# Optimization experiments

Hardware: AMD Instinct MI355X
Metric: run time of the kernel (lower is better)

## Reference

```python
"""Bidirectional hybrid encoder trunk: DEPTH post-norm (DeepNorm) layers, each one parallel mixer sub-layer.

Each layer runs three token mixers in parallel on the same normalised stream x (B, S, D).
  A: 2-D neighbourhood attention on a (ROWS x GRID_W) token grid with a learned 2-D relative position bias.
  B: grouped-query attention with per-head RMS-normed q/k and 2-D axial rotary (row / column), no mask.
  C: chunked gMLP spatial gating u * (W_s LN(v) + b) with a full (bidirectional) 128x128 W_s per channel group.
One combined input projection feeds all three mixers, their SiLU gate paths and the merge gates.
Each branch output is multiplied by SiLU(z_branch), projected to D_MODEL, weighted by a per-channel
sigmoid gate from the input, and the branches are summed. One output projection follows.
Residual: x <- LayerNorm(alpha * x + sublayer(x)) with alpha = (2*DEPTH)^(1/4).
Inputs: x (BATCH, SEQ, D_MODEL) float32 plus per-layer parameters stacked on a leading DEPTH axis.
Output: (BATCH, SEQ, D_MODEL).
"""
import jax, jax.numpy as jnp
from jax import lax

D_MODEL = 1024
BATCH = 8
SEQ = 2048
DEPTH = 2

GRID_W = 64
HEAD_DIM = 64
NA_HEADS = D_MODEL // 128
NA_WIDTH = NA_HEADS * HEAD_DIM
NA_KH_MAX = 8
NA_KW = 16
GQA_HEADS = D_MODEL // 128
GQA_KV_HEADS = max(1, GQA_HEADS // 4)
GQA_WIDTH = GQA_HEADS * HEAD_DIM
GQA_KV_WIDTH = GQA_KV_HEADS * HEAD_DIM
Q_BLOCK = 128
ROPE_THETA = 10000.0
ROPE_AXIS_DIM = HEAD_DIM // 2
SG_WIDTH = D_MODEL // 2
SG_GROUPS = SG_WIDTH // HEAD_DIM
SG_CHUNK = 128
N_BRANCH = 3
LN_EPS = 1e-5
RMS_EPS = 1e-6
DEEPNORM_ALPHA = (2.0 * DEPTH) ** 0.25
DEEPNORM_BETA = (8.0 * DEPTH) ** -0.25
IN_SPLITS = (NA_WIDTH, NA_WIDTH, NA_WIDTH, NA_WIDTH,
             GQA_WIDTH, GQA_KV_WIDTH, GQA_KV_WIDTH, GQA_WIDTH,
             SG_WIDTH, SG_WIDTH, SG_WIDTH,
             N_BRANCH * D_MODEL)
IN_WIDTH = 4 * NA_WIDTH + 2 * GQA_WIDTH + 2 * GQA_KV_WIDTH + 3 * SG_WIDTH + N_BRANCH * D_MODEL


def _split_points():
    pts, acc = [], 0
    for w in IN_SPLITS[:-1]:
        acc += w
        pts.append(acc)
    return pts


def layer_norm(x, g, b):
    xf = x.astype(jnp.float32)
    mu = jnp.mean(xf, axis=-1, keepdims=True)
    var = jnp.mean(jnp.square(xf - mu), axis=-1, keepdims=True)
    return ((xf - mu) * lax.rsqrt(var + LN_EPS)).astype(x.dtype) * g + b


def rms_norm(x, g):
    xf = x.astype(jnp.float32)
    ms = jnp.mean(jnp.square(xf), axis=-1, keepdims=True)
    return (xf * lax.rsqrt(ms + RMS_EPS)).astype(x.dtype) * g


def axial_rope_tables(s):
    t = jnp.arange(s)
    row = (t // GRID_W).astype(jnp.float32)
    col = (t % GRID_W).astype(jnp.float32)
    freqs = ROPE_THETA ** (-jnp.arange(0, ROPE_AXIS_DIM, 2, dtype=jnp.float32) / ROPE_AXIS_DIM)
    ang = jnp.concatenate([row[:, None] * freqs, col[:, None] * freqs], axis=-1)
    return jnp.cos(ang), jnp.sin(ang)


def apply_rope(x, cos, sin):
    xf = x.astype(jnp.float32).reshape(*x.shape[:-1], HEAD_DIM // 2, 2)
    x0, x1 = xf[..., 0], xf[..., 1]
    c = cos[None, :, None, :]
    s = sin[None, :, None, :]
    out = jnp.stack([x0 * c - x1 * s, x0 * s + x1 * c], axis=-1)
    return out.reshape(x.shape).astype(x.dtype)


def neighbourhood_attention(q, k, v, rpb):
    b, s, h, dh = q.shape
    rows = s // GRID_W
    kh = min(NA_KH_MAX, rows)
    r = jnp.arange(rows)
    row_start = jnp.clip(r - kh // 2, 0, rows - kh)
    key_rows = row_start[:, None] + jnp.arange(kh)[None, :]
    c = jnp.arange(GRID_W)
    col_start = jnp.clip(c - NA_KW // 2, 0, GRID_W - NA_KW)
    col_valid = (c[None, :] >= col_start[:, None]) & (c[None, :] < col_start[:, None] + NA_KW)
    qg = q.reshape(b, rows, GRID_W, h, dh)
    kg = k.reshape(b, rows, GRID_W, h, dh)[:, key_rows]
    vg = v.reshape(b, rows, GRID_W, h, dh)[:, key_rows]
    scores = jnp.einsum('brqhd,brjkhd->bhrqjk', qg, kg).astype(jnp.float32) * (dh ** -0.5)
    row_off = key_rows - r[:, None] + (NA_KH_MAX - 1)
    col_off = jnp.clip(c[None, :] - c[:, None] + (NA_KW - 1), 0, 2 * NA_KW - 2)
    bias = rpb[:, row_off[:, None, :, None], col_off[None, :, None, :]]
    scores = scores + bias.astype(jnp.float32)
    scores = jnp.where(col_valid[:, None, :], scores, jnp.float32(-1e30))
    shp = scores.shape
    p = jax.nn.softmax(scores.reshape(b, h, rows, GRID_W, kh * GRID_W), axis=-1)
    p = p.reshape(shp).astype(v.dtype)
    out = jnp.einsum('bhrqjk,brjkhd->brqhd', p, vg)
    return out.reshape(b, s, h * dh)


def gqa_attention(q, k, v):
    b, s, hq, dh = q.shape
    hkv = k.shape[2]
    grp = hq // hkv
    nblk = s // Q_BLOCK
    qb = q.reshape(b, nblk, Q_BLOCK, hkv, grp, dh).transpose(1, 0, 2, 3, 4, 5)
    scale = dh ** -0.5

    def block(qi):
        sc = jnp.einsum('bqkgd,bskd->bkgqs', qi, k).astype(jnp.float32) * scale
        p = jax.nn.softmax(sc, axis=-1).astype(v.dtype)
        return jnp.einsum('bkgqs,bskd->bqkgd', p, v)

    out = lax.map(block, qb)
    return out.transpose(1, 0, 2, 3, 4, 5).reshape(b, s, hq * dh)


def spatial_gating(u, v, ln_g, ln_b, w_s, b_s):
    b, s, wc = u.shape
    vn = layer_norm(v, ln_g, ln_b)
    vc = vn.reshape(b, s // SG_CHUNK, SG_CHUNK, SG_GROUPS, wc // SG_GROUPS)
    mixed = jnp.einsum('gmn,bcngd->bcmgd', w_s, vc) + b_s.T[None, None, :, :, None]
    return u * mixed.reshape(b, s, wc)


def hybrid_layer(x, w_in, b_in, na_rpb, q_norm_g, k_norm_g, sg_ln_g, sg_ln_b, sg_w, sg_b,
                 w_br_a, w_br_b, w_br_c, w_out, b_out, ln_g, ln_b, rope_cos, rope_sin):
    b, s, d = x.shape
    hcat = x @ w_in + b_in
    (na_q, na_k, na_v, na_z, gq_q, gq_k, gq_v, gq_z,
     sg_u, sg_v, sg_z, gates) = jnp.split(hcat, _split_points(), axis=-1)

    y_a = neighbourhood_attention(na_q.reshape(b, s, NA_HEADS, HEAD_DIM),
                                  na_k.reshape(b, s, NA_HEADS, HEAD_DIM),
                                  na_v.reshape(b, s, NA_HEADS, HEAD_DIM), na_rpb)
    p_a = (y_a * jax.nn.silu(na_z)) @ w_br_a

    q = apply_rope(rms_norm(gq_q.reshape(b, s, GQA_HEADS, HEAD_DIM), q_norm_g), rope_cos, rope_sin)
    k = apply_rope(rms_norm(gq_k.reshape(b, s, GQA_KV_HEADS, HEAD_DIM), k_norm_g), rope_cos, rope_sin)
    y_b = gqa_attention(q, k, gq_v.reshape(b, s, GQA_KV_HEADS, HEAD_DIM))
    p_b = (y_b * jax.nn.silu(gq_z)) @ w_br_b

    y_c = spatial_gating(sg_u, sg_v, sg_ln_g, sg_ln_b, sg_w, sg_b)
    p_c = (y_c * jax.nn.silu(sg_z)) @ w_br_c

    g = jax.nn.sigmoid(gates.reshape(b, s, N_BRANCH, d))
    merged = g[:, :, 0] * p_a + g[:, :, 1] * p_b + g[:, :, 2] * p_c
    sub = merged @ w_out + b_out
    return layer_norm(DEEPNORM_ALPHA * x + sub, ln_g, ln_b)


def setup_inputs(seed: int = 0) -> dict:
    key = jax.random.key(seed)
    ks = jax.random.split(key, 20)
    L, D = DEPTH, D_MODEL

    def nrm(k, shape, scale):
        return jax.random.normal(k, shape, jnp.float32) * scale

    return {
        "x": nrm(ks[0], (BATCH, SEQ, D), 1.0),
        "ln_in_g": 1.0 + nrm(ks[1], (D,), 0.02),
        "ln_in_b": nrm(ks[2], (D,), 0.02),
        "w_in": nrm(ks[3], (L, D, IN_WIDTH), D ** -0.5),
        "b_in": nrm(ks[4], (L, IN_WIDTH), 0.02),
        "na_rpb": nrm(ks[5], (L, NA_HEADS, 2 * NA_KH_MAX - 1, 2 * NA_KW - 1), 0.1),
        "q_norm_g": 1.0 + nrm(ks[6], (L, HEAD_DIM), 0.02),
        "k_norm_g": 1.0 + nrm(ks[7], (L, HEAD_DIM), 0.02),
        "sg_ln_g": 1.0 + nrm(ks[8], (L, SG_WIDTH), 0.02),
        "sg_ln_b": nrm(ks[9], (L, SG_WIDTH), 0.02),
        "sg_w": nrm(ks[10], (L, SG_GROUPS, SG_CHUNK, SG_CHUNK), SG_CHUNK ** -0.5),
        "sg_b": 1.0 + nrm(ks[11], (L, SG_GROUPS, SG_CHUNK), 0.02),
        "w_br_a": nrm(ks[12], (L, NA_WIDTH, D), NA_WIDTH ** -0.5),
        "w_br_b": nrm(ks[13], (L, GQA_WIDTH, D), GQA_WIDTH ** -0.5),
        "w_br_c": nrm(ks[14], (L, SG_WIDTH, D), SG_WIDTH ** -0.5),
        "w_out": nrm(ks[15], (L, D, D), (D ** -0.5) * DEEPNORM_BETA),
        "b_out": nrm(ks[16], (L, D), 0.02),
        "ln_post_g": 1.0 + nrm(ks[17], (L, D), 0.02),
        "ln_post_b": nrm(ks[18], (L, D), 0.02),
    }


def reference(x, ln_in_g, ln_in_b, w_in, b_in, na_rpb, q_norm_g, k_norm_g, sg_ln_g, sg_ln_b,
              sg_w, sg_b, w_br_a, w_br_b, w_br_c, w_out, b_out, ln_post_g, ln_post_b):
    s = x.shape[1]
    rope_cos, rope_sin = axial_rope_tables(s)
    h = layer_norm(x, ln_in_g, ln_in_b)
    for l in range(DEPTH):
        h = hybrid_layer(h, w_in[l], b_in[l], na_rpb[l], q_norm_g[l], k_norm_g[l],
                         sg_ln_g[l], sg_ln_b[l], sg_w[l], sg_b[l],
                         w_br_a[l], w_br_b[l], w_br_c[l], w_out[l], b_out[l],
                         ln_post_g[l], ln_post_b[l], rope_cos, rope_sin)
    return h
```

## Files before the change

kernel.hip:

```cpp
#include <hip/hip_runtime.h>
#include <hip/hip_cooperative_groups.h>
#include <cstdio>
#include <cstdint>
namespace cg = cooperative_groups;
namespace pg8 {
#define PG8_LAS __attribute__((address_space(3)))
typedef unsigned short bf16_t;
typedef short bf16x8 __attribute__((ext_vector_type(8)));
typedef float f32x4 __attribute__((ext_vector_type(4)));
typedef unsigned u32x4 __attribute__((ext_vector_type(4)));
constexpr int BM = 256, BK = 64, HALF = 128, HTB = HALF * BK * 2  , STAGE_BYTES = 8 * HTB, NXCD = 8, WGM = 8;

__host__ __device__ __forceinline__ int lds_byte(int r, int c) { const int st = (r >> 4) * 2 + (c >> 5), rr = r & 15, cc = c & 31, ob = rr * 64 + cc * 2; return st * 1024 + (ob ^ (((ob >> 9) & 1) << 5)); }
__host__ __device__ __forceinline__ void stage_rc(int b, int& R, int& C) { const int st = b / 1024, sb = b % 1024, swz = sb ^ (((sb >> 9) & 1) << 5); R = (st >> 1) * 16 + swz / 64; C = (st & 1) * 32 + (swz % 64) / 2; }
__host__ __device__ __forceinline__ int perm32(int rho) { const int n = rho >> 4, i = rho & 15; return 8 * (i >> 2) + 4 * n + (i & 3); }

struct Unit { int pm, pn; };
struct Gemm { const bf16_t* A; const bf16_t* Bt; int M, N, K, lda, ldb; };

struct StaticOrder {
    int nM, nN, nwg, G, c;
    __host__ __device__ void init(int M, int N, int G_, int c_) { nM = M / BM; nN = N / BM; nwg = nM * nN; G = G_; c = c_; }
    __host__ __device__ bool next(int i, Unit& u) const {
        const long L = (long)i * G + c; if (L >= nwg) return false;
        int wgid = (int)L; { const int q = nwg / NXCD, r = nwg % NXCD, xcd = wgid % NXCD, off = wgid / NXCD; wgid = (xcd < r ? xcd * (q + 1) : r * (q + 1) + (xcd - r) * q) + off; }
        const int nig = WGM * nN, gid = wgid / nig, fm = gid * WGM, gsz = (nM - fm) < WGM ? (nM - fm) : WGM;
        u.pm = fm + ((wgid % nig) % gsz); u.pn = (wgid % nig) / gsz; return true;
    }
    __device__ __forceinline__ void a_ready(const Unit&) const {}
    __device__ __forceinline__ void done(const Unit&) const {}
};

__device__ __forceinline__ unsigned cvt_pk_bf16(float lo, float hi) { unsigned r; asm volatile("v_cvt_pk_bf16_f32 %0, %1, %2" : "=v"(r) : "v"(lo), "v"(hi)); return r; }
__device__ __forceinline__ float bf_lo(unsigned w) { return __uint_as_float(w << 16); }
__device__ __forceinline__ float bf_hi(unsigned w) { return __uint_as_float(w & 0xffff0000u); }
constexpr float LOG2E = 1.4426950408889634f;
constexpr float C2 = 0.125f * LOG2E;
__device__ __forceinline__ float sigmoid_f(float x) { return __builtin_amdgcn_rcpf(1.0f + __builtin_amdgcn_exp2f(-x * LOG2E)); }

struct EpiIn {
    static constexpr bool PERM = true, AFTER_DRAIN = false, MIDHOOK = false;
    bf16_t* QU; bf16_t* REST; bf16_t* G; const float* biasv; const float* qg; const float* kg; int vt0;
    __device__ __forceinline__ void operator()(const f32x4 (&acc)[2][2][4][2], const Unit& u, int wr, int wc, int fr, int fq) const {
        const int vt = u.pn + vt0;
        const int vc0 = vt * 256 + wc * 64 + fq * 8;
        bf16_t* dst; int pitch, dcol;
        if (vt < 6) { dst = QU; pitch = 1536; dcol = vc0; } else if (vt < 19) { dst = REST; pitch = 3328; dcol = vc0 - 1536; } else { dst = G; pitch = 3072; dcol = vc0 - 4864; }
        int type = 0; float sc = 1.f; const float* ng = qg;
        if (vt < 2) sc = C2;
        else if (vt < 4) { type = 3; sc = C2; }
        else if (vt == 10 || vt == 11 || vt == 13 || vt == 14 || vt == 17 || vt == 18) type = 1;
        else if (vt == 12) { if (wc < 2) { type = 3; ng = kg; } }
        else if (vt >= 19) type = 2;
        f32x4 bv[2][2];
#pragma unroll
        for (int bj = 0; bj < 2; ++bj)
#pragma unroll
            for (int n = 0; n < 2; ++n) bv[bj][n] = *(const f32x4*)(biasv + vc0 + bj * 32 + 4 * n);
        const int row0 = u.pm * BM + wr * 64 + fr;
        if (type == 3) {
#pragma unroll
            for (int ai = 0; ai < 2; ++ai)
#pragma unroll
                for (int m = 0; m < 4; ++m) {
                    asm volatile("" ::: "memory");
                    int fqo = fq; asm volatile("" : "+v"(fqo));
                    const float* bp = biasv + vt * 256 + wc * 64 + fqo * 8; const float* gp = ng + fqo * 8;
                    const int row = row0 + ai * HALF + m * 16; const int s = row & 2047; const float pr = (float)(s >> 6), pc = (float)(s & 63);
                    float ss = 0.f;
#pragma unroll
                    for (int bj = 0; bj < 2; ++bj)
#pragma unroll
                        for (int n = 0; n < 2; ++n) { const f32x4 v = acc[ai][bj][m][n] + *(const f32x4*)(bp + bj * 32 + 4 * n); ss += (v[0] * v[0] + v[1] * v[1]) + (v[2] * v[2] + v[3] * v[3]); }
                    ss += __shfl_xor(ss, 16); ss += __shfl_xor(ss, 32);
                    const float rs = __builtin_amdgcn_rsqf(ss * (1.0f / 64.0f) + 1e-6f);
                    bf16_t* rowp = dst + (size_t)row * pitch + dcol;
#pragma unroll
                    for (int bj = 0; bj < 2; ++bj) { const float pos = bj ? pc : pr; u32x4 w;
#pragma unroll
                        for (int n = 0; n < 2; ++n) { const f32x4 v = (acc[ai][bj][m][n] + *(const f32x4*)(bp + bj * 32 + 4 * n)) * rs * *(const f32x4*)(gp + bj * 32 + 4 * n);
#pragma unroll
                            for (int h = 0; h < 2; ++h) { const float fr_ = __builtin_amdgcn_exp2f(-(float)(4 * fqo + 2 * n + h) * 0.8304820237218407f) * 0.15915494309189535f;
                                const float ang = pos * fr_; const float c = __builtin_amdgcn_cosf(ang), sn = __builtin_amdgcn_sinf(ang);
                                w[2 * n + h] = cvt_pk_bf16((v[2 * h] * c - v[2 * h + 1] * sn) * sc, (v[2 * h] * sn + v[2 * h + 1] * c) * sc); } }
                        *(u32x4*)(rowp + bj * 32) = w; }
                    __builtin_amdgcn_sched_barrier(0);
                }
        } else {
#pragma unroll
            for (int ai = 0; ai < 2; ++ai)
#pragma unroll
                for (int m = 0; m < 4; ++m) { bf16_t* rowp = dst + (size_t)(row0 + ai * HALF + m * 16) * pitch + dcol;
#pragma unroll
                    for (int bj = 0; bj < 2; ++bj) { f32x4 v0 = acc[ai][bj][m][0] + bv[bj][0], v1 = acc[ai][bj][m][1] + bv[bj][1];
                        if (type == 1) {
#pragma unroll
                            for (int e = 0; e < 4; ++e) { v0[e] *= sigmoid_f(v0[e]); v1[e] *= sigmoid_f(v1[e]); } }
                        else if (type == 2) {
#pragma unroll
                            for (int e = 0; e < 4; ++e) { v0[e] = fmaxf(sigmoid_f(v0[e]), 1e-30f); v1[e] = fmaxf(sigmoid_f(v1[e]), 1e-30f); } }
                        else { v0 = v0 * sc; v1 = v1 * sc; }
                        u32x4 w; w.x = cvt_pk_bf16(v0[0], v0[1]); w.y = cvt_pk_bf16(v0[2], v0[3]); w.z = cvt_pk_bf16(v1[0], v1[1]); w.w = cvt_pk_bf16(v1[2], v1[3]);
                        *(u32x4*)(rowp + bj * 32) = w; } }
        }
    }
};

struct EpiMerge {
    static constexpr bool PERM = true, AFTER_DRAIN = false, MIDHOOK = true;
    const bf16_t* G; bf16_t* O;
    __device__ __forceinline__ void mid(f32x4 (&acc)[2][2][4][2], const Unit& u, int seg, int wr, int wc, int fr, int fq) const {
        const int row0 = u.pm * BM + wr * 64 + fr, col0 = u.pn * BM + wc * 32 + 8 * fq;
        const bf16_t* gp = G + (size_t)row0 * 3072 + (seg - 1) * 1024 + col0;
#pragma unroll
        for (int ai = 0; ai < 2; ++ai)
#pragma unroll
            for (int m = 0; m < 4; ++m)
#pragma unroll
                for (int bj = 0; bj < 2; ++bj) { const bf16_t* p = gp + (size_t)(ai * HALF + m * 16) * 3072 + bj * HALF;
                    const u32x4 ga = *(const u32x4*)p, gb = *(const u32x4*)(p + 1024);
#pragma unroll
                    for (int e = 0; e < 2; ++e) {
                        acc[ai][bj][m][0][2 * e] *= bf_lo(ga[e]) * __builtin_amdgcn_rcpf(bf_lo(gb[e])); acc[ai][bj][m][0][2 * e + 1] *= bf_hi(ga[e]) * __builtin_amdgcn_rcpf(bf_hi(gb[e]));
                        acc[ai][bj][m][1][2 * e] *= bf_lo(ga[2 + e]) * __builtin_amdgcn_rcpf(bf_lo(gb[2 + e])); acc[ai][bj][m][1][2 * e + 1] *= bf_hi(ga[2 + e]) * __builtin_amdgcn_rcpf(bf_hi(gb[2 + e])); } }
    }
    __device__ __forceinline__ void operator()(const f32x4 (&acc)[2][2][4][2], const Unit& u, int wr, int wc, int fr, int fq) const {
        const int row0 = u.pm * BM + wr * 64 + fr, col0 = u.pn * BM + wc * 32 + 8 * fq;
#pragma unroll
        for (int ai = 0; ai < 2; ++ai)
#pragma unroll
            for (int m = 0; m < 4; ++m)
#pragma unroll
                for (int bj = 0; bj < 2; ++bj) { const size_t r = (size_t)(row0 + ai * HALF + m * 16);
                    const u32x4 g2 = *(const u32x4*)(G + r * 3072 + 2048 + col0 + bj * HALF);
                    const f32x4 a0 = acc[ai][bj][m][0], a1 = acc[ai][bj][m][1]; u32x4 w;
                    w.x = cvt_pk_bf16(a0[0] * bf_lo(g2.x), a0[1] * bf_hi(g2.x)); w.y = cvt_pk_bf16(a0[2] * bf_lo(g2.y), a0[3] * bf_hi(g2.y));
                    w.z = cvt_pk_bf16(a1[0] * bf_lo(g2.z), a1[1] * bf_hi(g2.z)); w.w = cvt_pk_bf16(a1[2] * bf_lo(g2.w), a1[3] * bf_hi(g2.w));
                    *(u32x4*)(O + r * 1024 + col0 + bj * HALF) = w; }
    }
};

struct EpiOut {
    static constexpr bool PERM = false, AFTER_DRAIN = false, MIDHOOK = false;
    float* H; const float* bias; float alpha; bool wr_en;
    __device__ __forceinline__ void operator()(const f32x4 (&acc)[2][2][4][2], const Unit& u, int wr, int wc, int fr, int fq) const {
        const int row0 = u.pm * BM + wr * 64 + fr, col0 = u.pn * BM + wc * 32 + 4 * fq;
        f32x4 bv[2][2];
#pragma unroll
        for (int bj = 0; bj < 2; ++bj)
#pragma unroll
            for (int n = 0; n < 2; ++n) bv[bj][n] = *(const f32x4*)(bias + col0 + bj * HALF + n * 16);
#pragma unroll
        for (int ai = 0; ai < 2; ++ai)
#pragma unroll
            for (int m = 0; m < 4; ++m) { float* rowp = H + (size_t)(row0 + ai * HALF + m * 16) * 1024 + col0;
#pragma unroll
                for (int bj = 0; bj < 2; ++bj)
// ... 353 lines not shown
#undef WAIT_BAR
}
constexpr int NWAVES = 8;
constexpr int BATCH = 8, SEQ = 2048, D = 1024, M = BATCH * SEQ, DEPTH = 2;
constexpr int INW = 7936, NMIX = 4864, NGATE = 3072, QUP = 1536, RESTP = 3328;
constexpr float LN_EPS = 1e-5f;
using pg8::LOG2E; using pg8::C2;
constexpr float ALPHA = 1.4142135623730951f;
constexpr size_t MiB = 1u << 20;
constexpr size_t WS_BIASV = 0;
constexpr size_t WS_WIN = 1 * MiB;
constexpr size_t WS_WBR = 32 * MiB;
constexpr size_t WS_WOUT = 38 * MiB;
constexpr size_t WS_SGW = 42 * MiB;
constexpr size_t WS_XN = 44 * MiB;
constexpr size_t WS_QU = 76 * MiB;
constexpr size_t WS_REST = 124 * MiB;
constexpr size_t WS_END = 229 * MiB;
constexpr int RING_OFF = 0;
constexpr int LDS_BYTES = 163840;
constexpr int MISC_OFF = LDS_BYTES - 64;
constexpr size_t WS_BAR = 228 * MiB;

#define GAS __attribute__((address_space(1)))
#define LAS __attribute__((address_space(3)))
typedef unsigned short bf16;
typedef unsigned v4u __attribute__((ext_vector_type(4)));
typedef unsigned v2u __attribute__((ext_vector_type(2)));
typedef float f32x4 __attribute__((ext_vector_type(4)));
typedef short bf16x8 __attribute__((ext_vector_type(8)));
#define LDS_WAIT() asm volatile("s_waitcnt lgkmcnt(0)" ::: "memory")
__device__ __forceinline__ unsigned f2bf(float f) { unsigned u = __builtin_bit_cast(unsigned, f); return (u + 0x7fffu + ((u >> 16) & 1u)) >> 16; }
__device__ __forceinline__ unsigned pk2(float lo, float hi) { return f2bf(lo) | (f2bf(hi) << 16); }
__device__ __forceinline__ float bflo(unsigned w) { return __uint_as_float(w << 16); }
__device__ __forceinline__ float bfhi(unsigned w) { return __uint_as_float(w & 0xffff0000u); }
__device__ __forceinline__ float wave_sum(float v) {
#pragma unroll
    for (int o = 1; o < 64; o <<= 1) v += __shfl_xor(v, o);
    return v;
}
__host__ __device__ __forceinline__ int v2l(int vc) {
    if (vc < 512) return vc;
    if (vc < 1024) return vc - 512 + 2048;
    if (vc < 1536) return vc - 1024 + 3328;
    if (vc < 2048) return vc - 1536 + 512;
    if (vc < 2560) return vc - 2048 + 1024;
    if (vc < 3072) return vc - 2560 + 1536;
    if (vc < 3200) return vc - 3072 + 2560;
    if (vc < 3328) return vc - 3200 + 2688;
    if (vc < 3840) return vc - 3328 + 2816;
    return vc;
}
__device__ __forceinline__ void transpose_item(const float* W, int N, int k0, int n0, bf16* WT, int ldt, int dst_row0, int kofs, LAS float* scr, int lane) {
#pragma unroll 8
    for (int i = 0; i < 32; ++i) { const int kk = 2 * i + (lane >> 5); scr[kk * 33 + (lane & 31)] = W[(size_t)(k0 + kk) * N + n0 + (lane & 31)]; }
    LDS_WAIT(); asm volatile("" ::: "memory");
    const int c = lane & 7;
#pragma unroll
    for (int j = 0; j < 4; ++j) { const int n = (lane >> 3) + 8 * j; const LAS float* s = scr + (8 * c) * 33 + n;
        v4u o; o.x = pk2(s[0 * 33], s[1 * 33]); o.y = pk2(s[2 * 33], s[3 * 33]); o.z = pk2(s[4 * 33], s[5 * 33]); o.w = pk2(s[6 * 33], s[7 * 33]);
        *(GAS v4u*)(WT + (size_t)(dst_row0 + n) * ldt + kofs + k0 + 8 * c) = o; }
    LDS_WAIT(); asm volatile("" ::: "memory");
}
__device__ __forceinline__ void ln_row(const float* xrow, const float* g, const float* bta, float* orow, bf16* brow, int lane, bool wr_en = true) {
    const GAS f32x4* xr = (const GAS f32x4*)xrow + lane;
    f32x4 v[4]; float s = 0.f;
#pragma unroll
    for (int j = 0; j < 4; ++j) { v[j] = xr[64 * j]; s += (v[j].x + v[j].y) + (v[j].z + v[j].w); }
    const float mean = wave_sum(s) * (1.f / D); float s2 = 0.f;
#pragma unroll
    for (int j = 0; j < 4; ++j) { v[j] = v[j] - mean; s2 += (v[j].x * v[j].x + v[j].y * v[j].y) + (v[j].z * v[j].z + v[j].w * v[j].w); }
    const float rstd = 1.f / sqrtf(wave_sum(s2) * (1.f / D) + LN_EPS);
    GAS f32x4* o4 = (GAS f32x4*)orow + lane; GAS v2u* o8 = (GAS v2u*)brow + lane;
#pragma unroll
    for (int j = 0; j < 4; ++j) { const f32x4 gg = ((const GAS f32x4*)g)[lane + 64 * j], bb = ((const GAS f32x4*)bta)[lane + 64 * j]; const f32x4 y = v[j] * rstd * gg + bb;
        if (wr_en) { o4[64 * j] = y; v2u w; w.x = pk2(y.x, y.y); w.y = pk2(y.z, y.w); o8[64 * j] = w; } }
}

#define RLX_AGENT __ATOMIC_RELAXED, __HIP_MEMORY_SCOPE_AGENT
#define XB_TMO      128
#define XB_XCNT(j)  (256  + 64 * (j))
#define XB_XSUB(j)  (1280 + 64 * (j))
#define XB_XGEN(j)  (2304 + 64 * (j))
#define XB_TOP      3328
#define XB_TOPGEN   3392
#define XCD_BAR_WORDS 3456
#define XB_SPIN_CAP (1u << 18)

__device__ __forceinline__ unsigned xb_ld(unsigned* p)              { return __hip_atomic_load(p, __ATOMIC_RELAXED, __HIP_MEMORY_SCOPE_AGENT); }
__device__ __forceinline__ unsigned xb_add(unsigned* p, unsigned v) { return __hip_atomic_fetch_add(p, v, __ATOMIC_RELAXED, __HIP_MEMORY_SCOPE_AGENT); }
__device__ __forceinline__ unsigned xb_xcc_id() { return (unsigned)__builtin_amdgcn_s_getreg((3 << 11) | 20) & 0xFu; }
#define XB_SPIN(cond, bar) do { unsigned _sp = 0; while (cond) { __builtin_amdgcn_s_sleep(1); \
    if ((++_sp & 255u) == 0u) { if (xb_ld(&(bar)[XB_TMO])) break; if (_sp > XB_SPIN_CAP) { atomicAdd(&(bar)[XB_TMO], 1u); break; } } } } while (0)

struct XcdBarrier {
    unsigned* bar; unsigned x;
    volatile LAS unsigned* st;
};

__device__ __forceinline__ XcdBarrier xcd_barrier_post(unsigned* bar, volatile LAS unsigned* st) {
    XcdBarrier b; b.bar = bar; b.x = xb_xcc_id(); b.st = st;
    if (threadIdx.x == 0) (void)xb_add(&bar[XB_XCNT(b.x)], 1u);
    return b;
}
__device__ __forceinline__ void xcd_barrier_complete(unsigned* bar, unsigned x, unsigned& nloc, unsigned& nx) {
    const unsigned G = gridDim.x * gridDim.y * gridDim.z;
    unsigned sum, cnt, mine, sp = 0u;
    for (;;) {
        sum = 0u; cnt = 0u; mine = 0u;
#pragma unroll
        for (unsigned j = 0; j < 16; ++j) { const unsigned c = xb_ld(&bar[XB_XCNT(j)]); sum += c; cnt += (c > 0u) ? 1u : 0u; mine = (j == x) ? c : mine; }
        if (sum == G) break;
        __builtin_amdgcn_s_sleep(1);
        if ((++sp & 255u) == 0u) { if (xb_ld(&bar[XB_TMO])) break; if (sp > XB_SPIN_CAP) { atomicAdd(&bar[XB_TMO], 1u); break; } }
    }
    nloc = mine > 0u ? mine : 1u; nx = cnt > 0u ? cnt : 1u;
}

__device__ __forceinline__ void xcd_barrier(const XcdBarrier& b) {
    asm volatile("s_waitcnt vmcnt(0)" ::: "memory");
    __syncthreads();
    if (threadIdx.x == 0) {
        unsigned* bar = b.bar;
        __builtin_amdgcn_s_waitcnt(0);
        unsigned nloc = b.st[0], nx = b.st[1];
        if (nloc == 0u) { xcd_barrier_complete(bar, b.x, nloc, nx); b.st[0] = nloc; b.st[1] = nx; }
        const unsigned old = xb_add(&bar[XB_XSUB(b.x)], 1u);
        const unsigned gen = old / nloc;
        if (old + 1u == (gen + 1u) * nloc) {
// ... 139 lines not shown
#pragma unroll
            for (int mb = 0; mb < 4; ++mb) acc[db][mb] = (f32x4){0.f, 0.f, 0.f, 0.f};
#pragma unroll
        for (int ks = 0; ks < 4; ++ks) { bf16x8 af[4], bfr[4];
#pragma unroll
            for (int db = 0; db < 4; ++db) { const int cl = gl * 64 + 16 * db + fr; af[db] = *(const LAS bf16x8*)(lds + cl * 256 + (((ks * 4 + fq) ^ (cl & 15)) << 4)); }
#pragma unroll
            for (int mb = 0; mb < 4; ++mb) bfr[mb] = *(const bf16x8*)(Wg + (size_t)(64 * mh + 16 * mb + fr) * 128 + ks * 32 + fq * 8);
#pragma unroll
            for (int db = 0; db < 4; ++db)
#pragma unroll
                for (int mb = 0; mb < 4; ++mb) acc[db][mb] = __builtin_amdgcn_mfma_f32_16x16x32_bf16(af[db], bfr[mb], acc[db][mb], 0, 0, 0); }
#pragma unroll
        for (int mb = 0; mb < 4; ++mb) { const int m = 64 * mh + 16 * mb + fr; const float bs = sgb[g * 128 + m];
#pragma unroll
            for (int db = 0; db < 4; ++db) { const int c = 64 * g + 16 * db + 4 * fq;
                const v2u uu = *(const v2u*)(Up + (size_t)m * QUP + c), zz = *(const v2u*)(Zp + (size_t)m * RESTP + c); const f32x4 a = acc[db][mb];
                v2u w; w.x = pk2(bflo(uu.x) * (a[0] + bs) * bflo(zz.x), bfhi(uu.x) * (a[1] + bs) * bfhi(zz.x)); w.y = pk2(bflo(uu.y) * (a[2] + bs) * bflo(zz.y), bfhi(uu.y) * (a[3] + bs) * bfhi(zz.y));
                if (wr_en) *(v2u*)(Up + (size_t)m * QUP + c) = w; } }
    }
    __syncthreads();
}
struct Args {
    const float *x, *ln_in_g, *ln_in_b, *w_in, *b_in, *na_rpb, *q_norm_g, *k_norm_g, *sg_ln_g, *sg_ln_b, *sg_w, *sg_b, *w_br_a, *w_br_b, *w_br_c, *w_out, *b_out, *ln_post_g, *ln_post_b;
    float* out; unsigned char* ws; int force; int pad;
};
#ifndef PROBE
#define PROBE 0
#endif
typedef const __attribute__((address_space(4))) Args* KArgs;
__device__ __forceinline__ KArgs kargs() { KArgs p = (KArgs)__builtin_amdgcn_kernarg_segment_ptr(); asm volatile("" : "+s"(p)); return p; }
#define WSP(off) ((unsigned char*)kargs()->ws + (off))
__global__ void __launch_bounds__(NWAVES * 64, 2) mega_fwd(Args a_unused) {
    extern __shared__ __attribute__((aligned(16))) unsigned char lds_raw[];
    cg::grid_group grid = cg::this_grid();
    LAS unsigned char* lds = (LAS unsigned char*)lds_raw;
    const int tid = threadIdx.x, lane = tid & 63, wave = __builtin_amdgcn_readfirstlane(tid >> 6);
    const int G = gridDim.x, bx = blockIdx.x; const int vcu = (G % 8 == 0) ? (bx % 8) * (G / 8) + bx / 8 : bx;
    if (tid < 16) ((LAS unsigned*)(lds + MISC_OFF))[tid] = 0u;
    if (bx == 0) { unsigned* barw = (unsigned*)WSP(WS_BAR); for (int i = tid; i < XCD_BAR_WORDS; i += NWAVES * 64) barw[i] = 0u; }
    __syncthreads();
    const int gw = vcu * NWAVES + wave, NGW = G * NWAVES;
#define BIASV ((float*)WSP(WS_BIASV))
#define WIN ((bf16*)WSP(WS_WIN))
#define WBR ((bf16*)WSP(WS_WBR))
#define WOUT ((bf16*)WSP(WS_WOUT))
#define SGW ((bf16*)WSP(WS_SGW))
#define XN ((bf16*)WSP(WS_XN))
#define QU ((bf16*)WSP(WS_QU))
#define REST ((bf16*)WSP(WS_REST))
#define GT REST
#define H (kargs()->out)

    for (int rep = 0; rep < ((PROBE & 64) ? 2 : 1); ++rep) {
        LAS float* scr = (LAS float*)(lds + wave * 16384);
        constexpr int I_IN = 16 * (INW / 32), I_BR = 8 * 32, I_OUT = 16 * 32;
        constexpr int PER_L = I_IN + 3 * I_BR + I_OUT, NITEMS = DEPTH * PER_L;
        for (int it = gw; it < NITEMS; it += NGW) {
            const int l = it / PER_L; int r = it % PER_L;
            if (r < I_IN) { const int kb = r / (INW / 32), pb = r % (INW / 32);
                const int tile = pb >> 3, wblk = pb & 7, bj = wblk >> 2, wc = wblk & 3; const int vc0 = tile * 256 + wc * 64 + bj * 32;
                transpose_item(kargs()->w_in + (size_t)l * D * INW, INW, 64 * kb, v2l(vc0), WIN + (size_t)l * INW * D, D, 32 * pb, 0, scr, lane); continue; }
            r -= I_IN;
            if (r < 3 * I_BR) { const int br = r / I_BR, q = r % I_BR, kb = q / 32, nb = q % 32; const float* W = (br == 0 ? kargs()->w_br_a : br == 1 ? kargs()->w_br_b : kargs()->w_br_c) + (size_t)l * 512 * D;
                transpose_item(W, D, 64 * kb, 32 * nb, WBR + (size_t)l * D * 1536, 1536, 32 * nb, 512 * br, scr, lane); continue; }
            r -= 3 * I_BR;
            { const int kb = r / 32, nb = r % 32; transpose_item(kargs()->w_out + (size_t)l * D * D, D, 64 * kb, 32 * nb, WOUT + (size_t)l * D * D, D, 32 * nb, 0, scr, lane); }
        }
        const int gt = (vcu * NWAVES + wave) * 64 + lane, NGT = NGW * 64;
        for (int i = gt; i < DEPTH * 8 * 128 * 128 / 2; i += NGT) { const float2 v = ((const float2*)kargs()->sg_w)[i]; ((unsigned*)SGW)[i] = pk2(v.x, v.y); }
        for (int i = gt; i < DEPTH * INW; i += NGT) { const int l = i / INW, p = i % INW; BIASV[i] = kargs()->b_in[l * INW + v2l(p)]; }
        for (int m = gw; m < M; m += NGW) ln_row(kargs()->x + (size_t)m * D, kargs()->ln_in_g, kargs()->ln_in_b, H + (size_t)m * D, XN + (size_t)m * D, lane);
    }
    grid.sync();
    (void)xcd_barrier_post((unsigned*)WSP(WS_BAR), (volatile LAS unsigned*)(lds + MISC_OFF));
#define GRID_BAR() do { XcdBarrier b_; b_.bar = (unsigned*)WSP(WS_BAR); b_.x = xb_xcc_id(); b_.st = (volatile LAS unsigned*)(lds + MISC_OFF); xcd_barrier(b_); } while (0)

    for (int l = 0; l < DEPTH; ++l) {
#ifndef NO_P1
        for (int rep = 0; rep < ((PROBE & 16) ? 2 : 1); ++rep) {
            pg8::Gemm g{XN, WIN + (size_t)l * INW * D, M, NMIX, D, D, D}; pg8::StaticOrder S; S.init(M, NMIX, G, bx);
            pg8::EpiIn E{QU, REST, GT, BIASV + l * INW, kargs()->q_norm_g + l * 64, kargs()->k_norm_g + l * 64, 0};
            pg8::gemm_phase<pg8::EpiIn, pg8::StaticOrder, true, true>(lds + RING_OFF, g, S, E);
        }
#endif
        GRID_BAR();
        {
            const attn_body::AttnTensors AT{(const attn_body::bf16*)(QU + 512), (const attn_body::bf16*)(REST + 1536), (const attn_body::bf16*)(REST + 1664), (const attn_body::bf16*)(REST + 1792), (attn_body::bf16*)(QU + 512)};
#ifndef NO_ATT
            for (int rep = 0; rep < ((PROBE & 8) ? 2 : 1); ++rep) { attn_body::attn_phase<8>((char*)lds_raw + RING_OFF, AT, vcu, G, (rep == ((PROBE & 8) ? 1 : 0)) || (kargs()->force != 0)); __syncthreads(); }
#endif
            __syncthreads();
#ifndef NO_NA
            for (int rep = 0; rep < ((PROBE & 2) ? 2 : 1); ++rep)
            for (int U = vcu; U < BATCH * 8 * 4; U += G) na_unit(lds, U >> 5, (U >> 2) & 7, U & 3, QU, REST, kargs()->na_rpb + (size_t)l * 8 * 465, (rep == ((PROBE & 2) ? 1 : 0)) || (kargs()->force != 0));
#endif
            __syncthreads();
#ifndef NO_SG
            for (int rep = 0; rep < ((PROBE & 4) ? 2 : 1); ++rep)
            for (int U = vcu; U < BATCH * 16 * 2; U += G) sg_unit(lds, U >> 5, (U >> 1) & 15, U & 1, QU, REST, kargs()->sg_ln_g + l * 512, kargs()->sg_ln_b + l * 512, SGW + (size_t)l * 8 * 128 * 128, kargs()->sg_b + l * 8 * 128, (rep == ((PROBE & 4) ? 1 : 0)) || (kargs()->force != 0));
#endif
        }
        GRID_BAR();
#ifndef NO_P1B
        for (int rep = 0; rep < ((PROBE & 32) ? 2 : 1); ++rep) {
            pg8::Gemm g{XN, WIN + (size_t)l * INW * D + (size_t)NMIX * D, M, NGATE, D, D, D}; pg8::StaticOrder S; S.init(M, NGATE, G, bx);
            pg8::EpiIn E{QU, REST, GT, BIASV + l * INW, kargs()->q_norm_g + l * 64, kargs()->k_norm_g + l * 64, 19};
            pg8::gemm_phase<pg8::EpiIn, pg8::StaticOrder, true, true>(lds + RING_OFF, g, S, E);
        }
#endif
        GRID_BAR();
#ifndef NO_P3
        for (int rep = 0; rep < ((PROBE & 32) ? 2 : 1); ++rep) {
            pg8::Gemm g{QU, WBR + (size_t)l * D * 1536, M, D, 1536, 1536, 1536}; pg8::StaticOrder S; S.init(M, D, G, bx);
            pg8::EpiMerge E{GT, XN};
            pg8::gemm_phase<pg8::EpiMerge, pg8::StaticOrder, true, true>(lds + RING_OFF, g, S, E);
        }
#endif
        GRID_BAR();
#ifndef NO_P4
        for (int rep = 0; rep < ((PROBE & 128) ? 2 : 1); ++rep) {
            pg8::Gemm g{XN, WOUT + (size_t)l * D * D, M, D, D, D, D}; pg8::StaticOrder S; S.init(M, D, G, bx);
            pg8::EpiOut E{H, kargs()->b_out + l * D, ALPHA, (rep == ((PROBE & 128) ? 1 : 0)) || (kargs()->force != 0)};
            pg8::gemm_phase<pg8::EpiOut, pg8::StaticOrder, true, true>(lds + RING_OFF, g, S, E);
        }
#endif
        GRID_BAR();
        for (int rep = 0; rep < ((PROBE & 256) ? 2 : 1); ++rep)
        for (int m = gw; m < M; m += NGW) ln_row(H + (size_t)m * D, kargs()->ln_post_g + l * D, kargs()->ln_post_b + l * D, H + (size_t)m * D, XN + (size_t)m * D, lane, (rep == ((PROBE & 256) ? 1 : 0)) || (kargs()->force != 0));
        if (l + 1 < DEPTH) GRID_BAR();
        if (PROBE & 1) { for (int i = 0; i < 6; ++i) GRID_BAR(); }
    }
}

extern "C" void kernel_launch(void* const* d_in, const int* in_sizes, int n_in, void* d_out, int out_size, void* d_ws, size_t ws_size, hipStream_t stream) {
    static int grid = 0;
    if (grid == 0) {
        if (n_in != 19 || in_sizes[0] != M * D || out_size != M * D || ws_size < WS_END) { fprintf(stderr, "kernel_launch: unexpected shapes (n_in %d, in0 %d, out %d, ws %zu); nothing launched\n", n_in, n_in > 0 ? in_sizes[0] : -1, out_size, ws_size); grid = -1; return; }
        int dev = 0, cus = 0, per_cu = 0;
        if (hipGetDevice(&dev) != hipSuccess || hipDeviceGetAttribute(&cus, hipDeviceAttributeMultiprocessorCount, dev) != hipSuccess) { grid = -1; return; }
        if (hipFuncSetAttribute((const void*)mega_fwd, hipFuncAttributeMaxDynamicSharedMemorySize, LDS_BYTES) != hipSuccess) { fprintf(stderr, "kernel_launch: hipFuncSetAttribute failed\n"); grid = -1; return; }
        if (hipOccupancyMaxActiveBlocksPerMultiprocessor(&per_cu, (const void*)mega_fwd, NWAVES * 64, LDS_BYTES) != hipSuccess || per_cu < 1) { fprintf(stderr, "kernel_launch: occupancy query reports %d\n", per_cu); per_cu = 1; }
        (void)hipGetLastError();
        grid = cus * per_cu;
    }
    if (grid < 0) return;
    Args a{};
    const float** f = (const float**)&a;
    for (int i = 0; i < 19; ++i) f[i] = (const float*)d_in[i];
    a.out = (float*)d_out; a.ws = (unsigned char*)d_ws;
    void* args[] = {&a};
    const hipError_t e = hipLaunchCooperativeKernel((const void*)mega_fwd, dim3(grid), dim3(NWAVES * 64), args, LDS_BYTES, stream);
    if (e != hipSuccess) fprintf(stderr, "kernel_launch: cooperative launch failed: %s (grid %d)\n", hipGetErrorString(e), grid);
}
```

Before: 1.320 ms.

## Split gate epilogue, batch LayerNorm rows, unroll depth loop, prefetch transposes

```diff
diff --git a/kernel.hip b/kernel.hip
--- a/kernel.hip
+++ b/kernel.hip
@@ -40,18 +40,17 @@
 
 struct EpiIn {
     static constexpr bool PERM = true, AFTER_DRAIN = false, MIDHOOK = false;
-    bf16_t* QU; bf16_t* REST; bf16_t* G; const float* biasv; const float* qg; const float* kg; int vt0;
+    bf16_t* QU; bf16_t* REST; const float* biasv; const float* qg; const float* kg;
     __device__ __forceinline__ void operator()(const f32x4 (&acc)[2][2][4][2], const Unit& u, int wr, int wc, int fr, int fq) const {
-        const int vt = u.pn + vt0;
+        const int vt = u.pn;
         const int vc0 = vt * 256 + wc * 64 + fq * 8;
         bf16_t* dst; int pitch, dcol;
-        if (vt < 6) { dst = QU; pitch = 1536; dcol = vc0; } else if (vt < 19) { dst = REST; pitch = 3328; dcol = vc0 - 1536; } else { dst = G; pitch = 3072; dcol = vc0 - 4864; }
+        if (vt < 6) { dst = QU; pitch = 1536; dcol = vc0; } else { dst = REST; pitch = 3328; dcol = vc0 - 1536; }
         int type = 0; float sc = 1.f; const float* ng = qg;
         if (vt < 2) sc = C2;
         else if (vt < 4) { type = 3; sc = C2; }
         else if (vt == 10 || vt == 11 || vt == 13 || vt == 14 || vt == 17 || vt == 18) type = 1;
         else if (vt == 12) { if (wc < 2) { type = 3; ng = kg; } }
-        else if (vt >= 19) type = 2;
         f32x4 bv[2][2];
 #pragma unroll
         for (int bj = 0; bj < 2; ++bj)
@@ -96,13 +95,34 @@
                         if (type == 1) {
 #pragma unroll
                             for (int e = 0; e < 4; ++e) { v0[e] *= sigmoid_f(v0[e]); v1[e] *= sigmoid_f(v1[e]); } }
-                        else if (type == 2) {
-#pragma unroll
-                            for (int e = 0; e < 4; ++e) { v0[e] = fmaxf(sigmoid_f(v0[e]), 1e-30f); v1[e] = fmaxf(sigmoid_f(v1[e]), 1e-30f); } }
                         else { v0 = v0 * sc; v1 = v1 * sc; }
                         u32x4 w; w.x = cvt_pk_bf16(v0[0], v0[1]); w.y = cvt_pk_bf16(v0[2], v0[3]); w.z = cvt_pk_bf16(v1[0], v1[1]); w.w = cvt_pk_bf16(v1[2], v1[3]);
                         *(u32x4*)(rowp + bj * 32) = w; } }
         }
+    }
+};
+
+struct EpiGate {
+    static constexpr bool PERM = true, AFTER_DRAIN = false, MIDHOOK = false;
+    bf16_t* G; const float* biasv;
+    __device__ __forceinline__ void operator()(const f32x4 (&acc)[2][2][4][2], const Unit& u, int wr, int wc, int fr, int fq) const {
+        const int vc0 = u.pn * 256 + wc * 64 + fq * 8;
+        f32x4 bv[2][2];
+#pragma unroll
+        for (int bj = 0; bj < 2; ++bj)
+#pragma unroll
+            for (int n = 0; n < 2; ++n) bv[bj][n] = *(const f32x4*)(biasv + vc0 + bj * 32 + 4 * n);
+        const int row0 = u.pm * BM + wr * 64 + fr;
+#pragma unroll
+        for (int ai = 0; ai < 2; ++ai)
+#pragma unroll
+            for (int m = 0; m < 4; ++m) { bf16_t* rowp = G + (size_t)(row0 + ai * HALF + m * 16) * 3072 + vc0;
+#pragma unroll
+                for (int bj = 0; bj < 2; ++bj) { f32x4 v0 = acc[ai][bj][m][0] + bv[bj][0], v1 = acc[ai][bj][m][1] + bv[bj][1];
+#pragma unroll
+                    for (int e = 0; e < 4; ++e) { v0[e] = fmaxf(sigmoid_f(v0[e]), 1e-30f); v1[e] = fmaxf(sigmoid_f(v1[e]), 1e-30f); }
+                    u32x4 w; w.x = cvt_pk_bf16(v0[0], v0[1]); w.y = cvt_pk_bf16(v0[2], v0[3]); w.z = cvt_pk_bf16(v1[0], v1[1]); w.w = cvt_pk_bf16(v1[2], v1[3]);
+                    *(u32x4*)(rowp + bj * 32) = w; } }
     }
 };
 
@@ -562,8 +582,11 @@
     return vc;
 }
 __device__ __forceinline__ void transpose_item(const float* W, int N, int k0, int n0, bf16* WT, int ldt, int dst_row0, int kofs, LAS float* scr, int lane) {
-#pragma unroll 8
-    for (int i = 0; i < 32; ++i) { const int kk = 2 * i + (lane >> 5); scr[kk * 33 + (lane & 31)] = W[(size_t)(k0 + kk) * N + n0 + (lane & 31)]; }
+    float tv[32];
+#pragma unroll
+    for (int i = 0; i < 32; ++i) tv[i] = __builtin_nontemporal_load(W + (size_t)(k0 + 2 * i + (lane >> 5)) * N + n0 + (lane & 31));
+#pragma unroll
+    for (int i = 0; i < 32; ++i) scr[(2 * i + (lane >> 5)) * 33 + (lane & 31)] = tv[i];
     LDS_WAIT(); asm volatile("" ::: "memory");
     const int c = lane & 7;
 #pragma unroll
@@ -572,19 +595,34 @@
         *(GAS v4u*)(WT + (size_t)(dst_row0 + n) * ldt + kofs + k0 + 8 * c) = o; }
     LDS_WAIT(); asm volatile("" ::: "memory");
 }
-__device__ __forceinline__ void ln_row(const float* xrow, const float* g, const float* bta, float* orow, bf16* brow, int lane, bool wr_en = true) {
-    const GAS f32x4* xr = (const GAS f32x4*)xrow + lane;
-    f32x4 v[4]; float s = 0.f;
-#pragma unroll
-    for (int j = 0; j < 4; ++j) { v[j] = xr[64 * j]; s += (v[j].x + v[j].y) + (v[j].z + v[j].w); }
-    const float mean = wave_sum(s) * (1.f / D); float s2 = 0.f;
-#pragma unroll
-    for (int j = 0; j < 4; ++j) { v[j] = v[j] - mean; s2 += (v[j].x * v[j].x + v[j].y * v[j].y) + (v[j].z * v[j].z + v[j].w * v[j].w); }
-    const float rstd = 1.f / sqrtf(wave_sum(s2) * (1.f / D) + LN_EPS);
-    GAS f32x4* o4 = (GAS f32x4*)orow + lane; GAS v2u* o8 = (GAS v2u*)brow + lane;
-#pragma unroll
-    for (int j = 0; j < 4; ++j) { const f32x4 gg = ((const GAS f32x4*)g)[lane + 64 * j], bb = ((const GAS f32x4*)bta)[lane + 64 * j]; const f32x4 y = v[j] * rstd * gg + bb;
-        if (wr_en) { o4[64 * j] = y; v2u w; w.x = pk2(y.x, y.y); w.y = pk2(y.z, y.w); o8[64 * j] = w; } }
+template <int NR> __device__ __forceinline__ void ln_rows(const float* xbase, int m0, int stride, int mmax, const float* g, const float* bta, float* obase, bf16* bbase, int lane, bool wr_en = true) {
+    f32x4 v[NR][4]; float s[NR];
+#pragma unroll
+    for (int r = 0; r < NR; ++r) { const int m = min(m0 + r * stride, mmax - 1); const GAS f32x4* xr = (const GAS f32x4*)(xbase + (size_t)m * D) + lane; s[r] = 0.f;
+#pragma unroll
+        for (int j = 0; j < 4; ++j) v[r][j] = xr[64 * j]; }
+#pragma unroll
+    for (int r = 0; r < NR; ++r)
+#pragma unroll
+        for (int j = 0; j < 4; ++j) s[r] += (v[r][j].x + v[r][j].y) + (v[r][j].z + v[r][j].w);
+#pragma unroll
+    for (int o = 1; o < 64; o <<= 1)
+#pragma unroll
+        for (int r = 0; r < NR; ++r) s[r] += __shfl_xor(s[r], o);
+    float s2[NR];
+#pragma unroll
+    for (int r = 0; r < NR; ++r) { const float mean = s[r] * (1.f / D); s2[r] = 0.f;
+#pragma unroll
+        for (int j = 0; j < 4; ++j) { v[r][j] = v[r][j] - mean; s2[r] += (v[r][j].x * v[r][j].x + v[r][j].y * v[r][j].y) + (v[r][j].z * v[r][j].z + v[r][j].w * v[r][j].w); } }
+#pragma unroll
+    for (int o = 1; o < 64; o <<= 1)
+#pragma unroll
+        for (int r = 0; r < NR; ++r) s2[r] += __shfl_xor(s2[r], o);
+#pragma unroll
+    for (int j = 0; j < 4; ++j) { const f32x4 gg = ((const GAS f32x4*)g)[lane + 64 * j], bb = ((const GAS f32x4*)bta)[lane + 64 * j];
+#pragma unroll
+        for (int r = 0; r < NR; ++r) { const int m = m0 + r * stride; const float rstd = 1.f / sqrtf(s2[r] * (1.f / D) + LN_EPS); const f32x4 y = v[r][j] * rstd * gg + bb;
+            if (wr_en && m < mmax) { ((GAS f32x4*)(obase + (size_t)m * D) + lane)[64 * j] = y; v2u w; w.x = pk2(y.x, y.y); w.y = pk2(y.z, y.w); ((GAS v2u*)(bbase + (size_t)m * D) + lane)[64 * j] = w; } } }
 }
 
 #define RLX_AGENT __ATOMIC_RELAXED, __HIP_MEMORY_SCOPE_AGENT
@@ -830,7 +868,13 @@
 #define GT REST
 #define H (kargs()->out)
 
-    for (int rep = 0; rep < ((PROBE & 64) ? 2 : 1); ++rep) {
+#define GRID_BAR() do { XcdBarrier b_; b_.bar = (unsigned*)WSP(WS_BAR); b_.x = xb_xcc_id(); b_.st = (volatile LAS unsigned*)(lds + MISC_OFF); xcd_barrier(b_); } while (0)
+#ifndef SKIPMASK
+#define SKIPMASK 0
+#endif
+#define SKIP(b) (SKIPMASK != 0 && pass == 0 && ((SKIPMASK) & (b)))
+    { constexpr int pass = 0;
+    if (!SKIP(1)) for (int rep = 0; rep < ((PROBE & 64) ? 2 : 1); ++rep) {
         LAS float* scr = (LAS float*)(lds + wave * 16384);
         constexpr int I_IN = 16 * (INW / 32), I_BR = 8 * 32, I_OUT = 16 * 32;
         constexpr int PER_L = I_IN + 3 * I_BR + I_OUT, NITEMS = DEPTH * PER_L;
@@ -848,17 +892,19 @@
         const int gt = (vcu * NWAVES + wave) * 64 + lane, NGT = NGW * 64;
         for (int i = gt; i < DEPTH * 8 * 128 * 128 / 2; i += NGT) { const float2 v = ((const float2*)kargs()->sg_w)[i]; ((unsigned*)SGW)[i] = pk2(v.x, v.y); }
         for (int i = gt; i < DEPTH * INW; i += NGT) { const int l = i / INW, p = i % INW; BIASV[i] = kargs()->b_in[l * INW + v2l(p)]; }
-        for (int m = gw; m < M; m += NGW) ln_row(kargs()->x + (size_t)m * D, kargs()->ln_in_g, kargs()->ln_in_b, H + (size_t)m * D, XN + (size_t)m * D, lane);
-    }
+        for (int m = gw; m < M; m += 4 * NGW) ln_rows<4>(kargs()->x, m, NGW, M, kargs()->ln_in_g, kargs()->ln_in_b, H, XN, lane);
+    }
+    if (pass > 0) GRID_BAR();
+    if (pass == 0) {
     grid.sync();
     (void)xcd_barrier_post((unsigned*)WSP(WS_BAR), (volatile LAS unsigned*)(lds + MISC_OFF));
-#define GRID_BAR() do { XcdBarrier b_; b_.bar = (unsigned*)WSP(WS_BAR); b_.x = xb_xcc_id(); b_.st = (volatile LAS unsigned*)(lds + MISC_OFF); xcd_barrier(b_); } while (0)
-
-    for (int l = 0; l < DEPTH; ++l) {
+    }
+
+    { constexpr int l = 0;
 #ifndef NO_P1
-        for (int rep = 0; rep < ((PROBE & 16) ? 2 : 1); ++rep) {
+        if (!SKIP(2)) for (int rep = 0; rep < ((PROBE & 16) ? 2 : 1); ++rep) {
             pg8::Gemm g{XN, WIN + (size_t)l * INW * D, M, NMIX, D, D, D}; pg8::StaticOrder S; S.init(M, NMIX, G, bx);
-            pg8::EpiIn E{QU, REST, GT, BIASV + l * INW, kargs()->q_norm_g + l * 64, kargs()->k_norm_g + l * 64, 0};
+            pg8::EpiIn E{QU, REST, BIASV + l * INW, kargs()->q_norm_g + l * 64, kargs()->k_norm_g + l * 64};
             pg8::gemm_phase<pg8::EpiIn, pg8::StaticOrder, true, true>(lds + RING_OFF, g, S, E);
         }
 #endif
@@ -866,30 +912,30 @@
         {
             const attn_body::AttnTensors AT{(const attn_body::bf16*)(QU + 512), (const attn_body::bf16*)(REST + 1536), (const attn_body::bf16*)(REST + 1664), (const attn_body::bf16*)(REST + 1792), (attn_body::bf16*)(QU + 512)};
 #ifndef NO_ATT
-            for (int rep = 0; rep < ((PROBE & 8) ? 2 : 1); ++rep) { attn_body::attn_phase<8>((char*)lds_raw + RING_OFF, AT, vcu, G, (rep == ((PROBE & 8) ? 1 : 0)) || (kargs()->force != 0)); __syncthreads(); }
+            if (!SKIP(4)) for (int rep = 0; rep < ((PROBE & 8) ? 2 : 1); ++rep) { attn_body::attn_phase<8>((char*)lds_raw + RING_OFF, AT, vcu, G, (rep == ((PROBE & 8) ? 1 : 0)) || (kargs()->force != 0)); __syncthreads(); }
 #endif
             __syncthreads();
 #ifndef NO_NA
-            for (int rep = 0; rep < ((PROBE & 2) ? 2 : 1); ++rep)
+            if (!SKIP(8)) for (int rep = 0; rep < ((PROBE & 2) ? 2 : 1); ++rep)
             for (int U = vcu; U < BATCH * 8 * 4; U += G) na_unit(lds, U >> 5, (U >> 2) & 7, U & 3, QU, REST, kargs()->na_rpb + (size_t)l * 8 * 465, (rep == ((PROBE & 2) ? 1 : 0)) || (kargs()->force != 0));
 #endif
             __syncthreads();
 #ifndef NO_SG
-            for (int rep = 0; rep < ((PROBE & 4) ? 2 : 1); ++rep)
+            if (!SKIP(16)) for (int rep = 0; rep < ((PROBE & 4) ? 2 : 1); ++rep)
             for (int U = vcu; U < BATCH * 16 * 2; U += G) sg_unit(lds, U >> 5, (U >> 1) & 15, U & 1, QU, REST, kargs()->sg_ln_g + l * 512, kargs()->sg_ln_b + l * 512, SGW + (size_t)l * 8 * 128 * 128, kargs()->sg_b + l * 8 * 128, (rep == ((PROBE & 4) ? 1 : 0)) || (kargs()->force != 0));
 #endif
         }
         GRID_BAR();
 #ifndef NO_P1B
-        for (int rep = 0; rep < ((PROBE & 32) ? 2 : 1); ++rep) {
+        if (!SKIP(32)) for (int rep = 0; rep < ((PROBE & 32) ? 2 : 1); ++rep) {
             pg8::Gemm g{XN, WIN + (size_t)l * INW * D + (size_t)NMIX * D, M, NGATE, D, D, D}; pg8::StaticOrder S; S.init(M, NGATE, G, bx);
-            pg8::EpiIn E{QU, REST, GT, BIASV + l * INW, kargs()->q_norm_g + l * 64, kargs()->k_norm_g + l * 64, 19};
-            pg8::gemm_phase<pg8::EpiIn, pg8::StaticOrder, true, true>(lds + RING_OFF, g, S, E);
+            pg8::EpiGate E{GT, BIASV + l * INW + NMIX};
+            pg8::gemm_phase<pg8::EpiGate, pg8::StaticOrder, true, true>(lds + RING_OFF, g, S, E);
         }
 #endif
         GRID_BAR();
 #ifndef NO_P3
-        for (int rep = 0; rep < ((PROBE & 32) ? 2 : 1); ++rep) {
+        if (!SKIP(64)) for (int rep = 0; rep < ((PROBE & 32) ? 2 : 1); ++rep) {
             pg8::Gemm g{QU, WBR + (size_t)l * D * 1536, M, D, 1536, 1536, 1536}; pg8::StaticOrder S; S.init(M, D, G, bx);
             pg8::EpiMerge E{GT, XN};
             pg8::gemm_phase<pg8::EpiMerge, pg8::StaticOrder, true, true>(lds + RING_OFF, g, S, E);
@@ -897,17 +943,73 @@
 #endif
         GRID_BAR();
 #ifndef NO_P4
-        for (int rep = 0; rep < ((PROBE & 128) ? 2 : 1); ++rep) {
+        if (!SKIP(128)) for (int rep = 0; rep < ((PROBE & 128) ? 2 : 1); ++rep) {
             pg8::Gemm g{XN, WOUT + (size_t)l * D * D, M, D, D, D, D}; pg8::StaticOrder S; S.init(M, D, G, bx);
             pg8::EpiOut E{H, kargs()->b_out + l * D, ALPHA, (rep == ((PROBE & 128) ? 1 : 0)) || (kargs()->force != 0)};
             pg8::gemm_phase<pg8::EpiOut, pg8::StaticOrder, true, true>(lds + RING_OFF, g, S, E);
         }
 #endif
         GRID_BAR();
-        for (int rep = 0; rep < ((PROBE & 256) ? 2 : 1); ++rep)
-        for (int m = gw; m < M; m += NGW) ln_row(H + (size_t)m * D, kargs()->ln_post_g + l * D, kargs()->ln_post_b + l * D, H + (size_t)m * D, XN + (size_t)m * D, lane, (rep == ((PROBE & 256) ? 1 : 0)) || (kargs()->force != 0));
+        if (!SKIP(256)) for (int rep = 0; rep < ((PROBE & 256) ? 2 : 1); ++rep)
+        for (int m = gw; m < M; m += 4 * NGW) ln_rows<4>(H, m, NGW, M, kargs()->ln_post_g + l * D, kargs()->ln_post_b + l * D, H, XN, lane, (rep == ((PROBE & 256) ? 1 : 0)) || (kargs()->force != 0));
         if (l + 1 < DEPTH) GRID_BAR();
         if (PROBE & 1) { for (int i = 0; i < 6; ++i) GRID_BAR(); }
+    }
+    { constexpr int l = 1;
+#ifndef NO_P1
+        if (!SKIP(2)) for (int rep = 0; rep < ((PROBE & 16) ? 2 : 1); ++rep) {
+            pg8::Gemm g{XN, WIN + (size_t)l * INW * D, M, NMIX, D, D, D}; pg8::StaticOrder S; S.init(M, NMIX, G, bx);
+            pg8::EpiIn E{QU, REST, BIASV + l * INW, kargs()->q_norm_g + l * 64, kargs()->k_norm_g + l * 64};
+            pg8::gemm_phase<pg8::EpiIn, pg8::StaticOrder, true, true>(lds + RING_OFF, g, S, E);
+        }
+#endif
+        GRID_BAR();
+        {
+            const attn_body::AttnTensors AT{(const attn_body::bf16*)(QU + 512), (const attn_body::bf16*)(REST + 1536), (const attn_body::bf16*)(REST + 1664), (const attn_body::bf16*)(REST + 1792), (attn_body::bf16*)(QU + 512)};
+#ifndef NO_ATT
+            if (!SKIP(4)) for (int rep = 0; rep < ((PROBE & 8) ? 2 : 1); ++rep) { attn_body::attn_phase<8>((char*)lds_raw + RING_OFF, AT, vcu, G, (rep == ((PROBE & 8) ? 1 : 0)) || (kargs()->force != 0)); __syncthreads(); }
+#endif
+            __syncthreads();
+#ifndef NO_NA
+            if (!SKIP(8)) for (int rep = 0; rep < ((PROBE & 2) ? 2 : 1); ++rep)
+            for (int U = vcu; U < BATCH * 8 * 4; U += G) na_unit(lds, U >> 5, (U >> 2) & 7, U & 3, QU, REST, kargs()->na_rpb + (size_t)l * 8 * 465, (rep == ((PROBE & 2) ? 1 : 0)) || (kargs()->force != 0));
+#endif
+            __syncthreads();
+#ifndef NO_SG
+            if (!SKIP(16)) for (int rep = 0; rep < ((PROBE & 4) ? 2 : 1); ++rep)
+            for (int U = vcu; U < BATCH * 16 * 2; U += G) sg_unit(lds, U >> 5, (U >> 1) & 15, U & 1, QU, REST, kargs()->sg_ln_g + l * 512, kargs()->sg_ln_b + l * 512, SGW + (size_t)l * 8 * 128 * 128, kargs()->sg_b + l * 8 * 128, (rep == ((PROBE & 4) ? 1 : 0)) || (kargs()->force != 0));
+#endif
+        }
+        GRID_BAR();
+#ifndef NO_P1B
+        if (!SKIP(32)) for (int rep = 0; rep < ((PROBE & 32) ? 2 : 1); ++rep) {
+            pg8::Gemm g{XN, WIN + (size_t)l * INW * D + (size_t)NMIX * D, M, NGATE, D, D, D}; pg8::StaticOrder S; S.init(M, NGATE, G, bx);
+            pg8::EpiGate E{GT, BIASV + l * INW + NMIX};
+            pg8::gemm_phase<pg8::EpiGate, pg8::StaticOrder, true, true>(lds + RING_OFF, g, S, E);
+        }
+#endif
+        GRID_BAR();
+#ifndef NO_P3
+        if (!SKIP(64)) for (int rep = 0; rep < ((PROBE & 32) ? 2 : 1); ++rep) {
+            pg8::Gemm g{QU, WBR + (size_t)l * D * 1536, M, D, 1536, 1536, 1536}; pg8::StaticOrder S; S.init(M, D, G, bx);
+            pg8::EpiMerge E{GT, XN};
+            pg8::gemm_phase<pg8::EpiMerge, pg8::StaticOrder, true, true>(lds + RING_OFF, g, S, E);
+        }
+#endif
+        GRID_BAR();
+#ifndef NO_P4
+        if (!SKIP(128)) for (int rep = 0; rep < ((PROBE & 128) ? 2 : 1); ++rep) {
+            pg8::Gemm g{XN, WOUT + (size_t)l * D * D, M, D, D, D, D}; pg8::StaticOrder S; S.init(M, D, G, bx);
+            pg8::EpiOut E{H, kargs()->b_out + l * D, ALPHA, (rep == ((PROBE & 128) ? 1 : 0)) || (kargs()->force != 0)};
+            pg8::gemm_phase<pg8::EpiOut, pg8::StaticOrder, true, true>(lds + RING_OFF, g, S, E);
+        }
+#endif
+        GRID_BAR();
+        if (!SKIP(256)) for (int rep = 0; rep < ((PROBE & 256) ? 2 : 1); ++rep)
+        for (int m = gw; m < M; m += 4 * NGW) ln_rows<4>(H, m, NGW, M, kargs()->ln_post_g + l * D, kargs()->ln_post_b + l * D, H, XN, lane, (rep == ((PROBE & 256) ? 1 : 0)) || (kargs()->force != 0));
+        if (l + 1 < DEPTH) GRID_BAR();
+        if (PROBE & 1) { for (int i = 0; i < 6; ++i) GRID_BAR(); }
+    }
     }
 }
 
```

Measured after the change: 1.241 ms. 6.0% less time.
